# Kernel optimization log

Hardware: AMD Instinct MI355X
Metric: run time of the kernel (lower is better)

## Reference

```python
"""Hybrid autoregressive decoder trunk of DEPTH post-norm (DeepNorm) layers.

Each layer is one mixer sub-layer made of three parallel head groups that all read
the same layer input (the previous layer's LayerNorm output):
  A: gated short convolution (width-3 depthwise, LFM2/Hymba style), 1/4 of mixing width
  B: sliding-window (128) grouped-query attention with learned per-head sinks, NoPE, 1/2
  C: Griffin RG-LRU after a width-4 causal depthwise conv, 1/4
One combined input projection produces every branch input and a SiLU gate path per branch.
Each branch output is RMS-normalised, multiplied by SiLU(gate), concatenated over head groups
and sent through one output projection; then x <- LayerNorm(alpha * x + out).

Inputs : x (BATCH, SEQ, D_MODEL) float32; per-layer parameters stacked on a leading DEPTH axis.
Output : (BATCH, SEQ, D_MODEL).
"""
import jax
import jax.numpy as jnp
from jax import lax
import numpy as np

D_MODEL = 4096
BATCH = 4
SEQ = 2048
DEPTH = 4

W_A = D_MODEL // 4
W_B = D_MODEL // 2
W_C = D_MODEL // 4
D_MIX = W_A + W_B + W_C
HEAD_DIM = 64
N_Q_HEADS = W_B // HEAD_DIM
KV_GROUP = 8
N_KV_HEADS = N_Q_HEADS // KV_GROUP
KV_W = N_KV_HEADS * HEAD_DIM
WINDOW = 128
BLOCK = 128
CONV_A = 3
CONV_C = 4
N_RG_HEADS = 8
RG_BLOCK = W_C // N_RG_HEADS
RG_C = 8.0
IN_W = 4 * W_A + (W_B + 2 * KV_W + W_B) + 2 * W_C
DEEPNORM_ALPHA = (2.0 * DEPTH) ** 0.25
DEEPNORM_BETA = (8.0 * DEPTH) ** -0.25
LN_EPS = 1e-5
RMS_EPS = 1e-6
NEG_INF = -1e30


def layer_norm(x, g, b):
    xf = x.astype(jnp.float32)
    mu = xf.mean(-1, keepdims=True)
    var = jnp.mean(jnp.square(xf - mu), -1, keepdims=True)
    y = (xf - mu) * lax.rsqrt(var + LN_EPS) * g.astype(jnp.float32) + b.astype(jnp.float32)
    return y.astype(x.dtype)


def rms_norm(x, g):
    xf = x.astype(jnp.float32)
    y = xf * lax.rsqrt(jnp.mean(xf * xf, -1, keepdims=True) + RMS_EPS) * g.astype(jnp.float32)
    return y.astype(x.dtype)


def causal_depthwise_conv(u, w):
    K = w.shape[0]
    S = u.shape[1]
    up = jnp.pad(u, ((0, 0), (K - 1, 0), (0, 0)))
    y = up[:, 0:S] * w[0]
    for k in range(1, K):
        y = y + up[:, k:k + S] * w[k]
    return y


def sliding_window_attention(q, k, v, sinks):
    B, S = q.shape[0], q.shape[1]
    nb = S // BLOCK
    qb = q.reshape(B, nb, BLOCK, N_KV_HEADS, KV_GROUP, HEAD_DIM)

    def with_prev(t):
        tb = t.reshape(B, nb, BLOCK, N_KV_HEADS, HEAD_DIM)
        prev = jnp.pad(tb, ((0, 0), (1, 0), (0, 0), (0, 0), (0, 0)))[:, :-1]
        return jnp.concatenate([prev, tb], axis=2)

    kk = with_prev(k)
    vv = with_prev(v)
    s = jnp.einsum("bnqhgd,bnkhd->bnhgqk", qb, kk).astype(jnp.float32) * (HEAD_DIM ** -0.5)
    qi = jnp.arange(BLOCK)[:, None]
    kj = jnp.arange(2 * BLOCK)[None, :]
    dist = qi + BLOCK - kj
    band = (dist >= 0) & (dist < WINDOW)
    blk = jnp.arange(nb)[:, None, None]
    valid = band[None] & ((blk > 0) | (kj[None] >= BLOCK))
    s = jnp.where(valid[None, :, None, None], s, NEG_INF)
    sink = sinks.astype(jnp.float32).reshape(N_KV_HEADS, KV_GROUP)[None, None, :, :, None, None]
    m = jnp.maximum(s.max(-1, keepdims=True), sink)
    p = jnp.exp(s - m)
    p = p / (p.sum(-1, keepdims=True) + jnp.exp(sink - m))
    o = jnp.einsum("bnhgqk,bnkhd->bnqhgd", p.astype(v.dtype), vv)
    return o.reshape(B, S, N_Q_HEADS * HEAD_DIM)


def rg_lru(xc, w_r, b_r, w_i, b_i, lam):
    B, S, _ = xc.shape
    xh = xc.reshape(B, S, N_RG_HEADS, RG_BLOCK)
    r = jax.nn.sigmoid(jnp.einsum("bshi,hij->bshj", xh, w_r).reshape(B, S, W_C) + b_r)
    i = jax.nn.sigmoid(jnp.einsum("bshi,hij->bshj", xh, w_i).reshape(B, S, W_C) + b_i)
    log_a = RG_C * r.astype(jnp.float32) * jax.nn.log_sigmoid(lam.astype(jnp.float32))
    a = jnp.exp(log_a)
    u = jnp.sqrt(-jnp.expm1(2.0 * log_a)) * (i * xc).astype(jnp.float32)

    def combine(c1, c2):
        a1, b1 = c1
        a2, b2 = c2
        return a1 * a2, a2 * b1 + b2

    _, hs = lax.associative_scan(combine, (a, u), axis=1)
    return hs.astype(xc.dtype)


def hybrid_layer(x, w_in, conv_a_w, sinks, conv_c_w, conv_c_b, gate_r_w, gate_r_b,
                 gate_i_w, gate_i_b, rg_lambda, norm_a, norm_b, norm_c, w_out, ln_g, ln_b):
    B, S, _ = x.shape
    h = jnp.einsum("bsd,de->bse", x, w_in)
    sizes = [W_A, W_A, W_A, W_A, W_B, KV_W, KV_W, W_B, W_C, W_C]
    offs = np.cumsum(sizes)[:-1].tolist()
    a_b, a_c, a_x, a_g, q, k, v, b_g, c_x, c_g = jnp.split(h, offs, axis=-1)
    y_a = a_b * causal_depthwise_conv(a_c * a_x, conv_a_w)
    y_b = sliding_window_attention(q.reshape(B, S, N_Q_HEADS, HEAD_DIM),
                                   k.reshape(B, S, N_KV_HEADS, HEAD_DIM),
                                   v.reshape(B, S, N_KV_HEADS, HEAD_DIM), sinks)
    xc = causal_depthwise_conv(c_x, conv_c_w) + conv_c_b
    y_c = rg_lru(xc, gate_r_w, gate_r_b, gate_i_w, gate_i_b, rg_lambda)
    mix = jnp.concatenate([rms_norm(y_a, norm_a) * jax.nn.silu(a_g),
                           rms_norm(y_b, norm_b) * jax.nn.silu(b_g),
                           rms_norm(y_c, norm_c) * jax.nn.silu(c_g)], axis=-1)
    out = jnp.einsum("bse,ed->bsd", mix, w_out)
    return layer_norm(DEEPNORM_ALPHA * x + out, ln_g, ln_b)


def setup_inputs(seed: int = 0) -> dict:
    key = jax.random.key(seed)
    ks = jax.random.split(key, 20)
    f32 = jnp.float32
    x = jax.random.normal(ks[0], (BATCH, SEQ, D_MODEL), f32)
    w_in = jax.random.normal(ks[1], (DEPTH, D_MODEL, IN_W), f32) * D_MODEL ** -0.5
    conv_a_w = jax.random.normal(ks[2], (DEPTH, CONV_A, W_A), f32) * CONV_A ** -0.5
    sinks = jax.random.normal(ks[3], (DEPTH, N_Q_HEADS), f32) * 0.5
    conv_c_w = jax.random.normal(ks[4], (DEPTH, CONV_C, W_C), f32) * CONV_C ** -0.5
    conv_c_b = jax.random.normal(ks[5], (DEPTH, W_C), f32) * 0.01
    gate_r_w = jax.random.normal(ks[6], (DEPTH, N_RG_HEADS, RG_BLOCK, RG_BLOCK), f32) * RG_BLOCK ** -0.5
    gate_r_b = jax.random.normal(ks[7], (DEPTH, W_C), f32) * 0.01
    gate_i_w = jax.random.normal(ks[8], (DEPTH, N_RG_HEADS, RG_BLOCK, RG_BLOCK), f32) * RG_BLOCK ** -0.5
    gate_i_b = jax.random.normal(ks[9], (DEPTH, W_C), f32) * 0.01
    a_pow_c = jax.random.uniform(ks[10], (DEPTH, W_C), f32, minval=0.9, maxval=0.999)
    a0 = a_pow_c ** (1.0 / RG_C)
    rg_lambda = jnp.log(a0) - jnp.log1p(-a0)
    norm_a = 1.0 + 0.01 * jax.random.normal(ks[11], (DEPTH, W_A), f32)
    norm_b = 1.0 + 0.01 * jax.random.normal(ks[12], (DEPTH, W_B), f32)
    norm_c = 1.0 + 0.01 * jax.random.normal(ks[13], (DEPTH, W_C), f32)
    w_out = jax.random.normal(ks[14], (DEPTH, D_MIX, D_MODEL), f32) * (D_MIX ** -0.5) * DEEPNORM_BETA
    ln_g = 1.0 + 0.01 * jax.random.normal(ks[15], (DEPTH, D_MODEL), f32)
    ln_b = 0.01 * jax.random.normal(ks[16], (DEPTH, D_MODEL), f32)
    return {"x": x, "w_in": w_in, "conv_a_w": conv_a_w, "sinks": sinks,
            "conv_c_w": conv_c_w, "conv_c_b": conv_c_b,
            "gate_r_w": gate_r_w, "gate_r_b": gate_r_b,
            "gate_i_w": gate_i_w, "gate_i_b": gate_i_b, "rg_lambda": rg_lambda,
            "norm_a": norm_a, "norm_b": norm_b, "norm_c": norm_c,
            "w_out": w_out, "ln_g": ln_g, "ln_b": ln_b}


def reference(x, w_in, conv_a_w, sinks, conv_c_w, conv_c_b, gate_r_w, gate_r_b,
              gate_i_w, gate_i_b, rg_lambda, norm_a, norm_b, norm_c, w_out, ln_g, ln_b):
    for l in range(DEPTH):
        x = hybrid_layer(x, w_in[l], conv_a_w[l], sinks[l], conv_c_w[l], conv_c_b[l],
                         gate_r_w[l], gate_r_b[l], gate_i_w[l], gate_i_b[l], rg_lambda[l],
                         norm_a[l], norm_b[l], norm_c[l], w_out[l], ln_g[l], ln_b[l])
    return x
```

## Files before the change

kernel.hip:

```cpp
#include <hip/hip_runtime.h>
#include <cstdio>
#include <cstdint>
namespace pg8 {
#define PG8_LAS __attribute__((address_space(3)))
typedef unsigned short bf16_t;
typedef short bf16x8 __attribute__((ext_vector_type(8)));
typedef float f32x4 __attribute__((ext_vector_type(4)));
typedef float f32x2 __attribute__((ext_vector_type(2)));
typedef unsigned u32x4 __attribute__((ext_vector_type(4)));
constexpr int BM = 256, BK = 64, HALF = 128, HTB = HALF * BK * 2  , STAGE_BYTES = 8 * HTB, NXCD = 8, WGM = 8;

__host__ __device__ __forceinline__ int lds_byte(int r, int c) { const int st = (r >> 4) * 2 + (c >> 5), rr = r & 15, cc = c & 31, ob = rr * 64 + cc * 2; return st * 1024 + (ob ^ (((ob >> 9) & 1) << 5)); }
__host__ __device__ __forceinline__ void stage_rc(int b, int& R, int& C) { const int st = b / 1024, sb = b % 1024, swz = sb ^ (((sb >> 9) & 1) << 5); R = (st >> 1) * 16 + swz / 64; C = (st & 1) * 32 + (swz % 64) / 2; }
__host__ __device__ __forceinline__ int perm32(int rho) { const int n = rho >> 4, i = rho & 15; return 8 * (i >> 2) + 4 * n + (i & 3); }

struct Unit { int pm, pn; };
struct Gemm { const bf16_t* A; const bf16_t* Bt; int M, N, K, ld; };

struct StaticOrder {
    int nM, nN, nwg, G, c;
    __host__ __device__ void init(int M, int N, int G_, int c_) { nM = M / BM; nN = N / BM; nwg = nM * nN; G = G_; c = c_; }
    __host__ __device__ bool next(int i, Unit& u) const {
        const long L = (long)i * G + c; if (L >= nwg) return false;
        int wgid = (int)L; { const int q = nwg / NXCD, r = nwg % NXCD, xcd = wgid % NXCD, off = wgid / NXCD; wgid = (xcd < r ? xcd * (q + 1) : r * (q + 1) + (xcd - r) * q) + off; }
        const int nig = WGM * nN, gid = wgid / nig, fm = gid * WGM, gsz = (nM - fm) < WGM ? (nM - fm) : WGM;
        u.pm = fm + ((wgid % nig) % gsz); u.pn = (wgid % nig) / gsz; return true;
    }
    __device__ __forceinline__ void a_ready(const Unit&) const {}
    __device__ __forceinline__ void done(const Unit&) const {}
};

struct OneUnit {
    int pm, pn, has;
    __host__ __device__ bool next(int i, Unit& u) const { if (i != 0 || !has) return false; u.pm = pm; u.pn = pn; return true; }
    __device__ __forceinline__ void a_ready(const Unit&) const {}
    __device__ __forceinline__ void done(const Unit&) const {}
};

__device__ __forceinline__ void fx_add(unsigned long long* p, float v) { atomicAdd(p, (unsigned long long)__float2ll_rn(v * 4294967296.f)); }
__device__ __forceinline__ float fx_get(const unsigned long long* p) { return (float)(long long)(*p) * 2.3283064365386963e-10f; }
__device__ __forceinline__ unsigned cvt_pk_bf16(float lo, float hi) { unsigned r; asm volatile("v_cvt_pk_bf16_f32 %0, %1, %2" : "=v"(r) : "v"(lo), "v"(hi)); return r; }

constexpr int TBL_ROW = 131072 + 2048;
constexpr int TBL_COL = TBL_ROW + 6 * 256 * 8;
struct EpiBf16LN {
    static constexpr bool PERM = true, AFTER_DRAIN = false, KSCALE = false;
    bf16_t* O; int ldc, pad;
    __device__ __forceinline__ void operator()(const f32x4 (&acc)[2][2][4][2], const Unit& u, int wr, int wc, int fr, int fq, int ui, PG8_LAS unsigned char* lds) const {
        const int row0 = u.pm * BM + wr * 64 + fr; const int col0 = u.pn * BM + wc * 32 + 8 * fq;
        const PG8_LAS f32x2* rt = (const PG8_LAS f32x2*)(lds + TBL_ROW) + ui * 256 + wr * 64 + fr;
        const PG8_LAS f32x4* ct = (const PG8_LAS f32x4*)(lds + TBL_COL + (ui * 256 + wc * 32 + 8 * fq) * 8);
        f32x4 cq[2][2][2];
#pragma unroll
        for (int bj = 0; bj < 2; ++bj)
#pragma unroll
            for (int n = 0; n < 2; ++n) { cq[bj][n][0] = ct[(bj * HALF + 4 * n) / 2]; cq[bj][n][1] = ct[(bj * HALF + 4 * n) / 2 + 1]; }
#pragma unroll
        for (int ai = 0; ai < 2; ++ai)
#pragma unroll
            for (int m = 0; m < 4; ++m) { bf16_t* rowp = O + (size_t)(row0 + ai * HALF + m * 16) * ldc + col0; const f32x2 ms = rt[ai * HALF + m * 16]; const float mu = ms.x, rs = ms.y;
#pragma unroll
                for (int bj = 0; bj < 2; ++bj) { float o[8];
#pragma unroll
                    for (int n = 0; n < 2; ++n) { const f32x4 v = acc[ai][bj][m][n];
                        o[4 * n + 0] = rs * (v[0] - mu * cq[bj][n][0][0]) + cq[bj][n][0][1]; o[4 * n + 1] = rs * (v[1] - mu * cq[bj][n][0][2]) + cq[bj][n][0][3];
                        o[4 * n + 2] = rs * (v[2] - mu * cq[bj][n][1][0]) + cq[bj][n][1][1]; o[4 * n + 3] = rs * (v[3] - mu * cq[bj][n][1][2]) + cq[bj][n][1][3]; }
                    u32x4 w; w.x = cvt_pk_bf16(o[0], o[1]); w.y = cvt_pk_bf16(o[2], o[3]); w.z = cvt_pk_bf16(o[4], o[5]); w.w = cvt_pk_bf16(o[6], o[7]);
                    *(u32x4*)(rowp + bj * HALF) = w; } }
    }
};
struct EpiResLN {
    static constexpr bool PERM = true, AFTER_DRAIN = false, KSCALE = true;
    static constexpr int KS1 = 16, KS2 = 48;
    bf16_t* Yb; unsigned long long* st; float alpha; int ldb;
    __device__ __forceinline__ void kscale(f32x4 (&acc)[2][2][4][2], int ui, int which, int wr, int fr, PG8_LAS unsigned char* lds) const {
        const PG8_LAS f32x4* tbl = (const PG8_LAS f32x4*)(lds + TBL_ROW) + ui * 256 + wr * 64 + fr;
#pragma unroll
        for (int ai = 0; ai < 2; ++ai)
#pragma unroll
            for (int m = 0; m < 4; ++m) { const f32x4 fv = tbl[ai * HALF + m * 16]; const float f = which ? fv[1] : fv[0];
#pragma unroll
                for (int bj = 0; bj < 2; ++bj)
#pragma unroll
                    for (int n = 0; n < 2; ++n) acc[ai][bj][m][n] = acc[ai][bj][m][n] * f; }
    }
    static __device__ __forceinline__ float lo16(unsigned w) { return __builtin_bit_cast(float, w << 16); }
    static __device__ __forceinline__ float hi16(unsigned w) { return __builtin_bit_cast(float, w & 0xffff0000u); }
    __device__ __forceinline__ void operator()(const f32x4 (&acc)[2][2][4][2], const Unit& u, int wr, int wc, int fr, int fq, int ui, PG8_LAS unsigned char* lds) const {
        const int row0 = u.pm * BM + wr * 64 + fr, col0 = u.pn * BM + wc * 32 + 8 * fq;
        const PG8_LAS f32x4* rt = (const PG8_LAS f32x4*)(lds + TBL_ROW) + ui * 256 + wr * 64 + fr;
        const PG8_LAS f32x4* ct = (const PG8_LAS f32x4*)(lds + TBL_COL + (ui * 256 + wc * 32 + 8 * fq) * 8);
        u32x4 A0[4][2];
#define EPI_LOAD(buf, stg) do { _Pragma("unroll") for (int bj_ = 0; bj_ < 2; ++bj_) { const int row_ = row0 + ((stg) >> 2) * HALF + ((stg) & 3) * 16; \
            A0[buf][bj_] = *(const u32x4*)(Yb + (size_t)row_ * ldb + col0 + bj_ * HALF); } } while (0)
        EPI_LOAD(0, 0); EPI_LOAD(1, 1); EPI_LOAD(2, 2);
        float sq[2][2];
#pragma unroll
        for (int stg = 0; stg < 8; ++stg) {
            const int ai = stg >> 2, m = stg & 3, mi = m & 1;
            if (stg + 3 < 8) { if (((stg + 3) & 3) == 0) EPI_LOAD(0, stg + 3); else if (((stg + 3) & 3) == 1) EPI_LOAD(1, stg + 3); else if (((stg + 3) & 3) == 2) EPI_LOAD(2, stg + 3); else EPI_LOAD(3, stg + 3); }
            asm volatile("" ::: "memory");
            { const int row = row0 + ai * HALF + m * 16; const f32x4 tv = rt[ai * HALF + m * 16]; const float mu = tv[2], rs = tv[3];
                float s = 0.f, q = 0.f;
#pragma unroll
                for (int bj = 0; bj < 2; ++bj) { const size_t oh = (size_t)row * ldb + col0 + bj * HALF;
                    const u32x4 w0 = ((stg & 3) == 0) ? A0[0][bj] : (((stg & 3) == 1) ? A0[1][bj] : (((stg & 3) == 2) ? A0[2][bj] : A0[3][bj]));
                    float xr[8];
#pragma unroll
                    for (int j = 0; j < 4; ++j) { const float ye = lo16(w0[j]), yo = hi16(w0[j]);
                        const f32x4 gb = ct[(bj * HALF) / 2 + j];
                        xr[2 * j] = (ye - mu) * rs * gb[0] + gb[1]; xr[2 * j + 1] = (yo - mu) * rs * gb[2] + gb[3]; }
                    float y[8];
#pragma unroll
                    for (int j = 0; j < 4; ++j) { y[j] = xr[j] * alpha + acc[ai][bj][m][0][j]; y[4 + j] = xr[4 + j] * alpha + acc[ai][bj][m][1][j]; }
#pragma unroll
                    for (int j = 0; j < 8; ++j) { s += y[j]; q += y[j] * y[j]; }
                    u32x4 hn;
#pragma unroll
                    for (int j = 0; j < 4; ++j) hn[j] = cvt_pk_bf16(y[2 * j], y[2 * j + 1]);
                    *(u32x4*)(Yb + oh) = hn; }
                s += __shfl_xor(s, 16); s += __shfl_xor(s, 32); q += __shfl_xor(q, 16); q += __shfl_xor(q, 32);
// ... 195 lines not shown
};

__device__ __forceinline__ XcdBarrier xcd_barrier_post(unsigned* bar, volatile LAS unsigned* st) {
    XcdBarrier b; b.bar = bar; b.x = xb_xcc_id(); b.st = st;
    if (threadIdx.x == 0) (void)xb_add(&bar[XB_XCNT(b.x)], 1u);
    return b;
}
__device__ __forceinline__ void xcd_barrier_complete(unsigned* bar, unsigned x, unsigned& nloc, unsigned& nx) {
    const unsigned G = gridDim.x * gridDim.y * gridDim.z;
    unsigned sum, cnt, mine, sp = 0u;
    for (;;) {
        sum = 0u; cnt = 0u; mine = 0u;
#pragma unroll
        for (unsigned j = 0; j < 16; ++j) { const unsigned c = xb_ld(&bar[XB_XCNT(j)]); sum += c; cnt += (c > 0u) ? 1u : 0u; mine = (j == x) ? c : mine; }
        if (sum == G) break;
        __builtin_amdgcn_s_sleep(1);
        if ((++sp & 255u) == 0u) { if (xb_ld(&bar[XB_TMO])) break; if (sp > XB_SPIN_CAP) { atomicAdd(&bar[XB_TMO], 1u); break; } }
    }
    nloc = mine > 0u ? mine : 1u; nx = cnt > 0u ? cnt : 1u;
}

__device__ __forceinline__ void xcd_barrier(const XcdBarrier& b) {
    asm volatile("s_waitcnt vmcnt(0)" ::: "memory");
    __syncthreads();
    if (threadIdx.x == 0) {
        unsigned* bar = b.bar;
        __builtin_amdgcn_s_waitcnt(0);
        unsigned nloc = b.st[0], nx = b.st[1];
        if (nloc == 0u) { xcd_barrier_complete(bar, b.x, nloc, nx); b.st[0] = nloc; b.st[1] = nx; }
        const unsigned old = xb_add(&bar[XB_XSUB(b.x)], 1u);
        const unsigned gen = old / nloc;
        if (old + 1u == (gen + 1u) * nloc) {
            __builtin_amdgcn_fence(__ATOMIC_RELEASE, "agent");
            asm volatile("s_waitcnt vmcnt(0)" ::: "memory");
            const unsigned og = xb_add(&bar[XB_TOP], 1u);
            const unsigned tg = og / nx;
            if (og + 1u == (tg + 1u) * nx) xb_add(&bar[XB_TOPGEN], 1u);
            else XB_SPIN(xb_ld(&bar[XB_TOPGEN]) == tg, bar);
            __builtin_amdgcn_fence(__ATOMIC_ACQUIRE, "agent");
            xb_add(&bar[XB_XGEN(b.x)], 1u);
            asm volatile("s_waitcnt vmcnt(0)" ::: "memory");
        } else {
            XB_SPIN(xb_ld(&bar[XB_XGEN(b.x)]) == gen, bar);
            __builtin_amdgcn_fence(__ATOMIC_ACQUIRE, "agent");
            asm volatile("s_waitcnt vmcnt(0)" ::: "memory");
        }
    }
    __syncthreads();
}
constexpr int NWAVES = 8, NTHR = 512;
constexpr int LDS_MISC = 131072 + 320, LDS_BYTES = 163840;
#define VM_WAIT() asm volatile("s_waitcnt vmcnt(0)" ::: "memory")

template <bool KPERM, bool GFOLD> __device__ __forceinline__ void convert_task(const float* __restrict__ W, bf16* __restrict__ WT, int ldt, int N, LAS float* scr, int nb, int kb0, int nkb, int lane,
                                                                               const float* __restrict__ gvec, const float* __restrict__ bvec, fx_t* __restrict__ Gout, fx_t* __restrict__ Bout) {
    const int n0 = 64 * nb, c = lane & 7, nr = lane >> 3;
    const __amdgpu_buffer_rsrc_t rsW = __builtin_amdgcn_make_buffer_rsrc((void*)W, (short)0, 0x7ffffff0, 0x00020000);
    float gacc[8], bacc[8];
#pragma unroll
    for (int j = 0; j < 8; ++j) { gacc[j] = 0.f; bacc[j] = 0.f; }
    for (int kb = kb0; kb < kb0 + nkb; ++kb) {
        const int k0 = 64 * kb;
        const int ks = KPERM ? (k0 < 1024 ? k0 + 3072 : (k0 < 3072 ? k0 : k0 - 3072)) : k0;
        const int kr = lane >> 4, cq = lane & 15;
        const int voff = (kr * N + 4 * cq) * 4;
        f32x4 r[16];
#pragma unroll
        for (int i = 0; i < 16; ++i) r[i] = __builtin_bit_cast(f32x4, __builtin_amdgcn_raw_buffer_load_b128(rsW, voff, ((ks + 4 * i) * N + n0) * 4, 2));
#pragma unroll
        for (int i = 0; i < 16; ++i) { const int row = 4 * i + kr; *(LAS f32x4*)(scr + row * 64 + ((4 * cq) ^ (8 * (row >> 3)))) = r[i]; }
        LDS_WAIT();
        float gk[8], bk[8];
        if (GFOLD) { const f32x4 g0 = *(const f32x4*)(gvec + k0 + 8 * c), g1 = *(const f32x4*)(gvec + k0 + 8 * c + 4), b0 = *(const f32x4*)(bvec + k0 + 8 * c), b1 = *(const f32x4*)(bvec + k0 + 8 * c + 4);
#pragma unroll
            for (int e = 0; e < 4; ++e) { gk[e] = g0[e]; gk[4 + e] = g1[e]; bk[e] = b0[e]; bk[4 + e] = b1[e]; } }
#pragma unroll
        for (int j = 0; j < 8; ++j) { const int n = nr + 8 * j; const LAS float* s = scr + (8 * c) * 64 + (n ^ (8 * c));
            float v[8];
#pragma unroll
            for (int e = 0; e < 8; ++e) { v[e] = s[e * 64]; if (GFOLD) { bacc[j] += bk[e] * v[e]; v[e] *= gk[e]; } }
            v4u o; o.x = pk2(v[0], v[1]); o.y = pk2(v[2], v[3]); o.z = pk2(v[4], v[5]); o.w = pk2(v[6], v[7]);
            *(v4u*)(WT + (size_t)(n0 + n) * ldt + k0 + 8 * c) = o;
            if (GFOLD) gacc[j] += ((bflo(o.x) + bfhi(o.x)) + (bflo(o.y) + bfhi(o.y))) + ((bflo(o.z) + bfhi(o.z)) + (bflo(o.w) + bfhi(o.w))); }
        LDS_WAIT();
    }
    if (GFOLD) {
#pragma unroll
        for (int j = 0; j < 8; ++j) { float gp = gacc[j], bp = bacc[j];
            gp += __shfl_xor(gp, 1); gp += __shfl_xor(gp, 2); gp += __shfl_xor(gp, 4); bp += __shfl_xor(bp, 1); bp += __shfl_xor(bp, 2); bp += __shfl_xor(bp, 4);
            if (c == 0) { pg8::fx_add(Gout + n0 + nr + 8 * j, gp); pg8::fx_add(Bout + n0 + nr + 8 * j, bp); } } }
}
constexpr int CV_NK = 2, CV_KQ = DM / 64 / CV_NK, CV_T_IN = (INW / 64) * CV_KQ, CV_T_OUT = (DM / 64) * CV_KQ, CV_T_L = CV_T_IN + CV_T_OUT;
__device__ __forceinline__ void convert_layer(const float* __restrict__ w_in, const float* __restrict__ w_out, const float* __restrict__ ln_g, const float* __restrict__ ln_b, unsigned char* ws, int ll, LAS float* scr, int wv, int nwv, int lane) {
    for (int r = wv; r < CV_T_L; r += nwv) {
        if (r < CV_T_IN) { const int kq = r % CV_KQ, nb = r / CV_KQ;
            if (ll == 0) convert_task<false, false>(w_in, (bf16*)(ws + WS_WIN), LDK, INW, scr, nb, kq * CV_NK, CV_NK, lane, nullptr, nullptr, nullptr, nullptr);
            else convert_task<false, true>(w_in + (size_t)ll * DM * INW, (bf16*)(ws + WS_WIN) + (size_t)ll * WIN_L, LDK, INW, scr, nb, kq * CV_NK, CV_NK, lane, ln_g + (size_t)(ll - 1) * DM, ln_b + (size_t)(ll - 1) * DM,
                                                (fx_t*)(ws + WS_CTL + CTL_GV) + (size_t)ll * INW, (fx_t*)(ws + WS_CTL + CTL_BV) + (size_t)ll * INW); }
        else { const int r2 = r - CV_T_IN, kq = r2 % CV_KQ, nb = r2 / CV_KQ;
            convert_task<true, false>(w_out + (size_t)ll * DMIX * DM, (bf16*)(ws + WS_WOUT) + (size_t)ll * WOUT_L, LDK, DM, scr, nb, kq * CV_NK, CV_NK, lane, nullptr, nullptr, nullptr, nullptr); }
    }
}

__device__ __forceinline__ void branch_a_pair(const bf16* __restrict__ h, const float* __restrict__ cw, const float* __restrict__ nrm, bf16* __restrict__ mix, int t0, int lane) {
    const int s0 = t0 % SEQ;
    const bf16* hr = h + (size_t)t0 * INW;
    float y[2][16], ss[2] = {0.f, 0.f}; v4u agk[2][2];
#pragma unroll
    for (int j = 0; j < 2; ++j) {
        const int ch0 = j * 512 + lane * 8;
        v4u cr[4], xr[4], ab[2];
#pragma unroll
        for (int i = 0; i < 4; ++i) { cr[i] = (v4u){0u, 0u, 0u, 0u}; xr[i] = (v4u){0u, 0u, 0u, 0u};
            if (i >= 2 || s0 > 0) { cr[i] = *(const v4u*)(hr + (long)(i - 2) * INW + OFF_AC + ch0); xr[i] = *(const v4u*)(hr + (long)(i - 2) * INW + OFF_AX + ch0); } }
#pragma unroll
        for (int i = 0; i < 2; ++i) { ab[i] = *(const v4u*)(hr + (size_t)i * INW + OFF_AB + ch0); agk[i][j] = *(const v4u*)(hr + (size_t)i * INW + OFF_AG + ch0); }
        float w0[8], w1[8], w2[8];
        { const f32x4 a0 = *(const f32x4*)(cw + ch0), a1 = *(const f32x4*)(cw + ch0 + 4), b0 = *(const f32x4*)(cw + 1024 + ch0), b1 = *(const f32x4*)(cw + 1024 + ch0 + 4),
                      c0 = *(const f32x4*)(cw + 2048 + ch0), c1 = *(const f32x4*)(cw + 2048 + ch0 + 4);
#pragma unroll
          for (int e = 0; e < 4; ++e) { w0[e] = a0[e]; w0[4 + e] = a1[e]; w1[e] = b0[e]; w1[4 + e] = b1[e]; w2[e] = c0[e]; w2[4 + e] = c1[e]; } }
        float p[4][8];
#pragma unroll
        for (int i = 0; i < 4; ++i)
#pragma unroll
            for (int e = 0; e < 8; ++e) { const int w = e >> 1; p[i][e] = (e & 1) ? bfhi(cr[i][w]) * bfhi(xr[i][w]) : bflo(cr[i][w]) * bflo(xr[i][w]); }
#pragma unroll
        for (int i = 0; i < 2; ++i)
#pragma unroll
            for (int e = 0; e < 8; ++e) { const int w = e >> 1;
                const float cv = w0[e] * p[i][e] + w1[e] * p[i + 1][e] + w2[e] * p[i + 2][e];
                const float yv = ((e & 1) ? bfhi(ab[i][w]) : bflo(ab[i][w])) * cv; y[i][j * 8 + e] = yv; ss[i] += yv * yv; }
    }
#pragma unroll
    for (int i = 0; i < 2; ++i) { const float rstd = rsqrtf(wave_sum(ss[i]) * (1.f / WA) + RMS_EPS);
#pragma unroll
        for (int j = 0; j < 2; ++j) { const int ch0 = j * 512 + lane * 8; const f32x4 n0 = *(const f32x4*)(nrm + ch0), n1 = *(const f32x4*)(nrm + ch0 + 4); const v4u ag = agk[i][j]; float ov[8];
#pragma unroll
            for (int e = 0; e < 8; ++e) { const int w = e >> 1; ov[e] = y[i][j * 8 + e] * rstd * ((e < 4) ? n0[e & 3] : n1[e & 3]) * silu((e & 1) ? bfhi(ag[w]) : bflo(ag[w])); }
            v4u o; o.x = pk2(ov[0], ov[1]); o.y = pk2(ov[2], ov[3]); o.z = pk2(ov[4], ov[5]); o.w = pk2(ov[6], ov[7]);
            *(v4u*)(mix + (size_t)(t0 + i) * LDK + MIX_A + ch0) = o; } }
}
typedef short s16x8 __attribute__((ext_vector_type(8)));
typedef float f32x16 __attribute__((ext_vector_type(16)));
typedef __bf16 bf16x2_t __attribute__((ext_vector_type(2)));
typedef float f32x2_t __attribute__((ext_vector_type(2)));
__device__ __forceinline__ unsigned cvtpk(float lo, float hi) { const f32x2_t v = {lo, hi}; return __builtin_bit_cast(unsigned, __builtin_convertvector(v, bf16x2_t)); }
constexpr int ATT_KROW = 144, ATT_VROW = 520, ATT_K_OFF = 0, ATT_V_OFF = 256 * ATT_KROW;
__device__ __forceinline__ void attn_unit(const bf16* __restrict__ h, const float* __restrict__ sinks, const float* __restrict__ nrm, bf16* __restrict__ mix, fx_t* __restrict__ ssb, LAS unsigned char* lds, int task, const int tid) {
    const int n = task & 15, kvh = (task >> 4) & 3, b = task >> 6;
    const int lane = tid & 63, wave = tid >> 6;
    for (int pc = tid; pc < 2048; pc += NTHR) {
        const int j = pc >> 3, q = pc & 7, pos = 128 * n - 128 + j;
        v4u kv = {0u, 0u, 0u, 0u}, vv = {0u, 0u, 0u, 0u};
        if (pos >= 0) { const bf16* row = h + (size_t)(b * SEQ + pos) * INW; kv = *(const v4u*)(row + OFF_K + kvh * 64 + 8 * q); vv = *(const v4u*)(row + OFF_V + kvh * 64 + 8 * q); }
        *(LAS v4u*)(lds + ATT_K_OFF + j * ATT_KROW + 16 * q) = kv;
        LAS unsigned short* vt = (LAS unsigned short*)(lds + ATT_V_OFF) + (8 * q) * (ATT_VROW / 2) + j;
#pragma unroll
        for (int e = 0; e < 8; ++e) vt[e * (ATT_VROW / 2)] = (unsigned short)((e & 1) ? (vv[e >> 1] >> 16) : (vv[e >> 1] & 0xffffu));
    }
    __syncthreads();
    const int hq = kvh * 8 + wave; const float sink = sinks[hq];
    const int r = lane & 31, hh = lane >> 5; const bool first_blk = (n == 0);
    constexpr float LOG2E = 1.44269504088896341f, SC = 0.125f * LOG2E;
    const size_t tq0 = (size_t)b * SEQ + 128 * n + r;
    s16x8 qf[4];
    { const bf16* hrow = h + tq0 * INW;
#pragma unroll
      for (int s = 0; s < 4; ++s) qf[s] = *(const s16x8*)(hrow + OFF_Q + hq * 64 + 8 * hh + 16 * s); }
#pragma unroll 1
    for (int qs = 0; qs < 4; ++qs) {
        const size_t t = tq0 + 32 * qs;
        s16x8 qn[4]; v2u gw[2][4];
        { const bf16* hrow = h + (t + (qs < 3 ? 32 : 0)) * INW;
#pragma unroll
          for (int s = 0; s < 4; ++s) qn[s] = *(const s16x8*)(hrow + OFF_Q + hq * 64 + 8 * hh + 16 * s);
          const bf16* grow = h + t * INW;
#pragma unroll
          for (int dt = 0; dt < 2; ++dt)
// ... 160 lines not shown
#pragma unroll
        for (int i = 0; i < RG_TOK / 8; ++i) { const int row = wave * (RG_TOK / 8) + i;
            const v2u hw = *(const LAS v2u*)(lds + RG_HP_OFF + row * RG_HP_ROW + 8 * lane);
            const float y0 = bflo(hw.x) + bfhi(hw.x) * c0, y1 = bflo(hw.y) + bfhi(hw.y) * c1;
            ssq[i] = y0 * y0 + y1 * y1;
            *(unsigned*)(mix + (tb + i) * LDK + MIX_C + hd * 128 + 2 * lane) = cvtpk(y0 * n0 * silu(bflo(gwv[i])), y1 * n1 * silu(bfhi(gwv[i]))); }
#pragma unroll
        for (int st = 0; st < 4; ++st) { const int hm = 8 >> st, bit = 1 << st;
            const bool up = (lane & bit) != 0;
#pragma unroll
            for (int k = 0; k < hm; ++k) { const float mine = up ? ssq[k + hm] : ssq[k], other = up ? ssq[k] : ssq[k + hm]; ssq[k] = mine + __shfl_xor(other, bit); } }
        float tot = ssq[0]; tot += __shfl_xor(tot, 16); tot += __shfl_xor(tot, 32);
        if (lane < 16) { const int row = 8 * (lane & 1) + 4 * ((lane >> 1) & 1) + 2 * ((lane >> 2) & 1) + ((lane >> 3) & 1); pg8::fx_add(ssc + tb + row, tot); }
    }
    __syncthreads();
}
__device__ __forceinline__ void final_ln_token(const bf16* __restrict__ yb, const fx_t* __restrict__ st, const float* __restrict__ g, const float* __restrict__ bta, float* __restrict__ xo, int t, int lane) {
    const float s = pg8::fx_get(st + 2 * (size_t)t), q = pg8::fx_get(st + 2 * (size_t)t + 1);
    const float mean = s * (1.f / DM), rstd = rsqrtf(fmaxf(q * (1.f / DM) - mean * mean, 0.f) + LN_EPS);
#pragma unroll
    for (int j = 0; j < 8; ++j) { const int cc = 8 * (lane + 64 * j);
        const v4u hw = *(const v4u*)(yb + (size_t)t * LDK + cc);
        const f32x4 g0 = *(const f32x4*)(g + cc), g1 = *(const f32x4*)(g + cc + 4), b0 = *(const f32x4*)(bta + cc), b1 = *(const f32x4*)(bta + cc + 4);
        f32x4 o0, o1;
        o0[0] = (bflo(hw[0]) - mean) * rstd * g0[0] + b0[0]; o0[1] = (bfhi(hw[0]) - mean) * rstd * g0[1] + b0[1];
        o0[2] = (bflo(hw[1]) - mean) * rstd * g0[2] + b0[2]; o0[3] = (bfhi(hw[1]) - mean) * rstd * g0[3] + b0[3];
        o1[0] = (bflo(hw[2]) - mean) * rstd * g1[0] + b1[0]; o1[1] = (bfhi(hw[2]) - mean) * rstd * g1[1] + b1[1];
        o1[2] = (bflo(hw[3]) - mean) * rstd * g1[2] + b1[2]; o1[3] = (bfhi(hw[3]) - mean) * rstd * g1[3] + b1[3];
        __builtin_nontemporal_store(o0, (f32x4*)(xo + (size_t)t * DM + cc)); __builtin_nontemporal_store(o1, (f32x4*)(xo + (size_t)t * DM + cc + 4)); }
}

struct Args { const float* in[17]; float* out; unsigned char* ws; };
#define KA_AS __attribute__((address_space(4)))
#define AIN(k) (*(const float* const KA_AS*)(ka_ + 8 * (k)))
#define AOUT (*(float* const KA_AS*)(ka_ + 8 * 17))
#define AWS (*(unsigned char* const KA_AS*)(ka_ + 8 * 18))
#define TZ_INIT() const KA_AS unsigned char* ka_ = (const KA_AS unsigned char*)__builtin_amdgcn_kernarg_segment_ptr(); asm volatile("" : "+s"(ka_)); int lz = l_; asm volatile("" : "+s"(lz)); const int l = lz; (void)l; int tz = threadIdx.x; asm volatile("" : "+v"(tz)); const int tid = tz, lane = tz & 63, wave = __builtin_amdgcn_readfirstlane(tz >> 6); const int G = gridDim.x, gw = blockIdx.x * NWAVES + wave, NGW = G * NWAVES; (void)tid; (void)lane; (void)gw; (void)NGW
__global__ void __launch_bounds__(NTHR, 2) fwd(Args args) {
    extern __shared__ __attribute__((aligned(16))) unsigned char lds_raw[];
    LAS unsigned char* lds = (LAS unsigned char*)lds_raw;
    volatile LAS unsigned* MISC = (volatile LAS unsigned*)(lds + LDS_MISC);
    for (int u = threadIdx.x; u < (LDS_BYTES - 131072) / 4; u += NTHR) ((LAS unsigned*)(lds + 131072))[u] = 0u;
    __syncthreads();
    (void)xcd_barrier_post((unsigned*)(args.ws + WS_CTL) + 4096, MISC + 8);
#define GRID_BARRIER() do { XcdBarrier b_; b_.bar = (unsigned*)(args.ws + WS_CTL) + 4096; b_.x = xb_xcc_id(); b_.st = (volatile LAS unsigned*)(lds + LDS_MISC) + 8; xcd_barrier(b_); } while (0)
#define WSP(T, off) ((T*)(AWS + (off)))

    {
        const int l_ = 0; TZ_INIT();
        LAS float* scr = (LAS float*)(lds + wave * 16384);
        for (int ll = 0; ll < DEPTH; ++ll) convert_layer(AIN(1), AIN(14), AIN(15), AIN(16), AWS, ll, scr, gw, NGW, lane);
        for (int it = gw; it < DEPTH * 2 * 8 * 2; it += NGW) {
            const int nb = it & 1, hd = (it >> 1) & 7, gate = (it >> 4) & 1, ll = it >> 5;
            convert_task<false, false>(AIN(gate ? 8 : 6) + ((size_t)ll * 8 + hd) * 128 * 128, WSP(bf16, WS_WG) + (((size_t)ll * 2 + gate) * 8 + hd) * 128 * 128, 128, 128, scr, nb, 0, 2, lane, nullptr, nullptr, nullptr, nullptr); }
        const float* x = AIN(0); bf16* xb = WSP(bf16, WS_XB);
        { const size_t total = (size_t)M * DM / 8, S = (size_t)G * NTHR;
          for (size_t i = (size_t)blockIdx.x * NTHR + tid; i < total; i += 4 * S) {
            f32x4 a[4], b[4];
#pragma unroll
            for (int u = 0; u < 4; ++u) { const size_t iu = i + u * S; if (iu < total) { a[u] = __builtin_nontemporal_load((const f32x4*)x + 2 * iu); b[u] = __builtin_nontemporal_load((const f32x4*)x + 2 * iu + 1); } }
#pragma unroll
            for (int u = 0; u < 4; ++u) { const size_t iu = i + u * S; if (iu < total) {
                v4u o; o.x = pk2(a[u][0], a[u][1]); o.y = pk2(a[u][2], a[u][3]); o.z = pk2(b[u][0], b[u][1]); o.w = pk2(b[u][2], b[u][3]);
                const size_t row = iu / (DM / 8), cc = iu % (DM / 8);
                *(v4u*)(xb + row * LDK + 8 * cc) = o; } } } }
    }
    GRID_BARRIER();
    for (int l_ = 0; l_ < DEPTH; ++l_) {
#define GEMM1_TABLES(S_) do { const fx_t* stp = WSP(fx_t, WS_CTL + CTL_ST) + (size_t)(l > 0 ? l - 1 : 0) * M * 2; const fx_t* Gv = WSP(fx_t, WS_CTL + CTL_GV) + (size_t)l * INW; const fx_t* Bvv = WSP(fx_t, WS_CTL + CTL_BV) + (size_t)l * INW; \
            _Pragma("unroll") for (int i = 0; i < 6; ++i) { pg8::Unit u; if ((S_).next(i, u)) { \
                if (tid < 256) { float mu = 0.f, rs = 1.f; \
                    if (l > 0) { const float s = pg8::fx_get(stp + 2 * (size_t)(u.pm * 256 + tid)), q = pg8::fx_get(stp + 2 * (size_t)(u.pm * 256 + tid) + 1); mu = s * (1.f / DM); rs = rsqrtf(fmaxf(q * (1.f / DM) - mu * mu, 0.f) + LN_EPS); } \
                    ((LAS pg8::f32x2*)(lds + pg8::TBL_ROW))[i * 256 + tid] = (pg8::f32x2){mu, rs}; } \
                else { const int cidx = u.pn * 256 + tid - 256; float gg = 0.f, bb = 0.f; if (l > 0) { gg = pg8::fx_get(Gv + cidx); bb = pg8::fx_get(Bvv + cidx); } \
                    ((LAS pg8::f32x2*)(lds + pg8::TBL_COL))[i * 256 + tid - 256] = (pg8::f32x2){gg, bb}; } } } } while (0)
        { TZ_INIT();
          pg8::Gemm g; g.A = WSP(bf16, WS_XB); g.Bt = WSP(bf16, WS_WIN) + (size_t)l * WIN_L; g.M = M; g.N = INW - 512; g.K = DM; g.ld = LDK; pg8::EpiBf16LN E; E.O = WSP(bf16, WS_H); E.ldc = INW; E.pad = 0;
          pg8::StaticOrder S; S.init(M, INW - 512, G, (int)blockIdx.x);
          auto pre = [&]() { GEMM1_TABLES(S); };
          pg8::gemm_phase<pg8::EpiBf16LN, pg8::StaticOrder, true, true>(lds, g, S, E, tid, pre); }
        GRID_BARRIER();
        { TZ_INIT();
          pg8::Gemm g; g.A = WSP(bf16, WS_XB); g.Bt = WSP(bf16, WS_WIN) + (size_t)l * WIN_L; g.M = M; g.N = INW; g.K = DM; g.ld = LDK; pg8::EpiBf16LN E; E.O = WSP(bf16, WS_H); E.ldc = INW; E.pad = 0;
          pg8::OneUnit S; { const int bx = (int)blockIdx.x, x = bx & 7, idx = bx >> 3; S.has = (bx < 64) ? 1 : 0; S.pm = 4 * x + (idx >> 1); S.pn = (INW / 256 - 2) + (idx & 1); }
          if (S.has) { auto pre = [&]() { GEMM1_TABLES(S); }; pg8::gemm_phase<pg8::EpiBf16LN, pg8::OneUnit, false, true>(lds, g, S, E, tid, pre);
              VM_WAIT(); __syncthreads();
              if (tid == 0) { __builtin_amdgcn_fence(__ATOMIC_RELEASE, "agent"); VM_WAIT();
                  __hip_atomic_fetch_add(WSP(unsigned, WS_CTL + CTL_RF) + 64 * l + S.pm * 2 + (S.pn - (INW / 256 - 2)), 1u, __ATOMIC_RELAXED, __HIP_MEMORY_SCOPE_AGENT); } } }
#define Q_NEXT() do { if (tid == 0) *qw = __hip_atomic_fetch_add(qctr, 1u, __ATOMIC_RELAXED, __HIP_MEMORY_SCOPE_AGENT); __syncthreads(); tk = (int)__builtin_amdgcn_readfirstlane((int)*qw); __syncthreads(); } while (0)
        { TZ_INIT();
          unsigned* qctr = WSP(unsigned, WS_CTL + CTL_Q) + 64 * l; LAS unsigned* qw = (LAS unsigned*)(lds + LDS_MISC) + 16; int tk;
          fx_t* ssb = WSP(fx_t, WS_CTL + CTL_SS) + (size_t)(2 * l) * M;
          Q_NEXT();
          while (tk < 256) { attn_unit(WSP(bf16, WS_H), AIN(3) + (size_t)l * NQH, AIN(12) + (size_t)l * WB, WSP(bf16, WS_MIX), ssb, lds, tk, tid); Q_NEXT(); } }
        { TZ_INIT();
          unsigned* qctr = WSP(unsigned, WS_CTL + CTL_Q) + 64 * l; LAS unsigned* qw = (LAS unsigned*)(lds + LDS_MISC) + 16; int tk = (int)__builtin_amdgcn_readfirstlane((int)*qw);
          fx_t* ssc = WSP(fx_t, WS_CTL + CTL_SS) + (size_t)(2 * l + 1) * M;
          while (tk < 512) { const int r = tk - 256;
              rg_unit(WSP(bf16, WS_H), AIN(4) + (size_t)l * 4 * WC, AIN(5) + (size_t)l * WC, WSP(bf16, WS_WG) + (size_t)l * 2 * 8 * 128 * 128, AIN(7) + (size_t)l * WC, AIN(9) + (size_t)l * WC,
                      AIN(10) + (size_t)l * WC, AIN(13) + (size_t)l * WC, WSP(bf16, WS_MIX), ssc, WSP(unsigned long long, WS_CTL + CTL_GR), WSP(unsigned, WS_CTL) + 8, (unsigned)(l + 1), lds, r >> 4, r & 3, (r >> 2) & 3, tid);
              Q_NEXT(); } }
        { TZ_INIT();
          unsigned* qctr = WSP(unsigned, WS_CTL + CTL_Q) + 64 * l; LAS unsigned* qw = (LAS unsigned*)(lds + LDS_MISC) + 16; int tk = (int)__builtin_amdgcn_readfirstlane((int)*qw);
          while (tk < 768) { const int t0 = 32 * (tk - 512) + 4 * wave;
              branch_a_pair(WSP(bf16, WS_H), AIN(2) + (size_t)l * 3 * WA, AIN(11) + (size_t)l * WA, WSP(bf16, WS_MIX), t0, lane);
              branch_a_pair(WSP(bf16, WS_H), AIN(2) + (size_t)l * 3 * WA, AIN(11) + (size_t)l * WA, WSP(bf16, WS_MIX), t0 + 2, lane);
              Q_NEXT(); } }
// ... 51 lines not shown
```

Measured before the change: 4.049 ms.

## Fuse conv-branch gate product into input-projection GEMM epilogue via column permutation

The input-projection weight columns for the two multiplied branch-A streams are reordered during conversion so that matching 64-column blocks sit in the same 256-wide GEMM tile. The GEMM epilogue then multiplies the two halves and stores a single product stream instead of both. The downstream short-conv kernel loads one pre-multiplied input instead of two and skips the elementwise product. This cuts global stores and loads for that branch, but adds a permutation that the epilogue, the converter and the consumer offsets must all agree on.

After: 3.980 ms. No clear change (-1.7%).

```diff
diff --git a/kernel.hip b/kernel.hip
--- a/kernel.hip
+++ b/kernel.hip
@@ -48,6 +48,7 @@
     bf16_t* O; int ldc, pad;
     __device__ __forceinline__ void operator()(const f32x4 (&acc)[2][2][4][2], const Unit& u, int wr, int wc, int fr, int fq, int ui, PG8_LAS unsigned char* lds) const {
         const int row0 = u.pm * BM + wr * 64 + fr; const int col0 = u.pn * BM + wc * 32 + 8 * fq;
+        const bool prod = (u.pn >= 4) && (u.pn < 12); const int pcol = 1024 + (u.pn - 4) * HALF + wc * 32 + 8 * fq;
         const PG8_LAS f32x2* rt = (const PG8_LAS f32x2*)(lds + TBL_ROW) + ui * 256 + wr * 64 + fr;
         const PG8_LAS f32x4* ct = (const PG8_LAS f32x4*)(lds + TBL_COL + (ui * 256 + wc * 32 + 8 * fq) * 8);
         f32x4 cq[2][2][2];
@@ -58,15 +59,21 @@
 #pragma unroll
         for (int ai = 0; ai < 2; ++ai)
 #pragma unroll
-            for (int m = 0; m < 4; ++m) { bf16_t* rowp = O + (size_t)(row0 + ai * HALF + m * 16) * ldc + col0; const f32x2 ms = rt[ai * HALF + m * 16]; const float mu = ms.x, rs = ms.y;
-#pragma unroll
-                for (int bj = 0; bj < 2; ++bj) { float o[8];
+            for (int m = 0; m < 4; ++m) { bf16_t* rowp = O + (size_t)(row0 + ai * HALF + m * 16) * ldc; const f32x2 ms = rt[ai * HALF + m * 16]; const float mu = ms.x, rs = ms.y;
+                float o[2][8];
+#pragma unroll
+                for (int bj = 0; bj < 2; ++bj)
 #pragma unroll
                     for (int n = 0; n < 2; ++n) { const f32x4 v = acc[ai][bj][m][n];
-                        o[4 * n + 0] = rs * (v[0] - mu * cq[bj][n][0][0]) + cq[bj][n][0][1]; o[4 * n + 1] = rs * (v[1] - mu * cq[bj][n][0][2]) + cq[bj][n][0][3];
-                        o[4 * n + 2] = rs * (v[2] - mu * cq[bj][n][1][0]) + cq[bj][n][1][1]; o[4 * n + 3] = rs * (v[3] - mu * cq[bj][n][1][2]) + cq[bj][n][1][3]; }
-                    u32x4 w; w.x = cvt_pk_bf16(o[0], o[1]); w.y = cvt_pk_bf16(o[2], o[3]); w.z = cvt_pk_bf16(o[4], o[5]); w.w = cvt_pk_bf16(o[6], o[7]);
-                    *(u32x4*)(rowp + bj * HALF) = w; } }
+                        o[bj][4 * n + 0] = rs * (v[0] - mu * cq[bj][n][0][0]) + cq[bj][n][0][1]; o[bj][4 * n + 1] = rs * (v[1] - mu * cq[bj][n][0][2]) + cq[bj][n][0][3];
+                        o[bj][4 * n + 2] = rs * (v[2] - mu * cq[bj][n][1][0]) + cq[bj][n][1][1]; o[bj][4 * n + 3] = rs * (v[3] - mu * cq[bj][n][1][2]) + cq[bj][n][1][3]; }
+                if (prod) {
+                    u32x4 w; w.x = cvt_pk_bf16(o[0][0] * o[1][0], o[0][1] * o[1][1]); w.y = cvt_pk_bf16(o[0][2] * o[1][2], o[0][3] * o[1][3]); w.z = cvt_pk_bf16(o[0][4] * o[1][4], o[0][5] * o[1][5]); w.w = cvt_pk_bf16(o[0][6] * o[1][6], o[0][7] * o[1][7]);
+                    *(u32x4*)(rowp + pcol) = w;
+                } else {
+#pragma unroll
+                    for (int bj = 0; bj < 2; ++bj) { u32x4 w; w.x = cvt_pk_bf16(o[bj][0], o[bj][1]); w.y = cvt_pk_bf16(o[bj][2], o[bj][3]); w.z = cvt_pk_bf16(o[bj][4], o[bj][5]); w.w = cvt_pk_bf16(o[bj][6], o[bj][7]);
+                        *(u32x4*)(rowp + col0 + bj * HALF) = w; } } }
     }
 };
 struct EpiResLN {
@@ -368,9 +375,9 @@
 constexpr int LDS_MISC = 131072 + 320, LDS_BYTES = 163840;
 #define VM_WAIT() asm volatile("s_waitcnt vmcnt(0)" ::: "memory")
 
-template <bool KPERM, bool GFOLD> __device__ __forceinline__ void convert_task(const float* __restrict__ W, bf16* __restrict__ WT, int ldt, int N, LAS float* scr, int nb, int kb0, int nkb, int lane,
+template <bool KPERM, bool GFOLD> __device__ __forceinline__ void convert_task(const float* __restrict__ W, bf16* __restrict__ WT, int ldt, int N, LAS float* scr, int nb, int nbd, int kb0, int nkb, int lane,
                                                                                const float* __restrict__ gvec, const float* __restrict__ bvec, fx_t* __restrict__ Gout, fx_t* __restrict__ Bout) {
-    const int n0 = 64 * nb, c = lane & 7, nr = lane >> 3;
+    const int n0 = 64 * nb, n0d = 64 * nbd, c = lane & 7, nr = lane >> 3;
     const __amdgpu_buffer_rsrc_t rsW = __builtin_amdgcn_make_buffer_rsrc((void*)W, (short)0, 0x7ffffff0, 0x00020000);
     float gacc[8], bacc[8];
 #pragma unroll
@@ -396,7 +403,7 @@
 #pragma unroll
             for (int e = 0; e < 8; ++e) { v[e] = s[e * 64]; if (GFOLD) { bacc[j] += bk[e] * v[e]; v[e] *= gk[e]; } }
             v4u o; o.x = pk2(v[0], v[1]); o.y = pk2(v[2], v[3]); o.z = pk2(v[4], v[5]); o.w = pk2(v[6], v[7]);
-            *(v4u*)(WT + (size_t)(n0 + n) * ldt + k0 + 8 * c) = o;
+            *(v4u*)(WT + (size_t)(n0d + n) * ldt + k0 + 8 * c) = o;
             if (GFOLD) gacc[j] += ((bflo(o.x) + bfhi(o.x)) + (bflo(o.y) + bfhi(o.y))) + ((bflo(o.z) + bfhi(o.z)) + (bflo(o.w) + bfhi(o.w))); }
         LDS_WAIT();
     }
@@ -404,17 +411,18 @@
 #pragma unroll
         for (int j = 0; j < 8; ++j) { float gp = gacc[j], bp = bacc[j];
             gp += __shfl_xor(gp, 1); gp += __shfl_xor(gp, 2); gp += __shfl_xor(gp, 4); bp += __shfl_xor(bp, 1); bp += __shfl_xor(bp, 2); bp += __shfl_xor(bp, 4);
-            if (c == 0) { pg8::fx_add(Gout + n0 + nr + 8 * j, gp); pg8::fx_add(Bout + n0 + nr + 8 * j, bp); } } }
-}
+            if (c == 0) { pg8::fx_add(Gout + n0d + nr + 8 * j, gp); pg8::fx_add(Bout + n0d + nr + 8 * j, bp); } } }
+}
+__device__ __forceinline__ int win_dst_block(int nb) { return (nb >= 16 && nb < 32) ? 16 + 4 * ((nb - 16) >> 1) + ((nb - 16) & 1) : ((nb >= 32 && nb < 48) ? 18 + 4 * ((nb - 32) >> 1) + ((nb - 32) & 1) : nb); }
 constexpr int CV_NK = 2, CV_KQ = DM / 64 / CV_NK, CV_T_IN = (INW / 64) * CV_KQ, CV_T_OUT = (DM / 64) * CV_KQ, CV_T_L = CV_T_IN + CV_T_OUT;
 __device__ __forceinline__ void convert_layer(const float* __restrict__ w_in, const float* __restrict__ w_out, const float* __restrict__ ln_g, const float* __restrict__ ln_b, unsigned char* ws, int ll, LAS float* scr, int wv, int nwv, int lane) {
     for (int r = wv; r < CV_T_L; r += nwv) {
         if (r < CV_T_IN) { const int kq = r % CV_KQ, nb = r / CV_KQ;
-            if (ll == 0) convert_task<false, false>(w_in, (bf16*)(ws + WS_WIN), LDK, INW, scr, nb, kq * CV_NK, CV_NK, lane, nullptr, nullptr, nullptr, nullptr);
-            else convert_task<false, true>(w_in + (size_t)ll * DM * INW, (bf16*)(ws + WS_WIN) + (size_t)ll * WIN_L, LDK, INW, scr, nb, kq * CV_NK, CV_NK, lane, ln_g + (size_t)(ll - 1) * DM, ln_b + (size_t)(ll - 1) * DM,
+            if (ll == 0) convert_task<false, false>(w_in, (bf16*)(ws + WS_WIN), LDK, INW, scr, nb, win_dst_block(nb), kq * CV_NK, CV_NK, lane, nullptr, nullptr, nullptr, nullptr);
+            else convert_task<false, true>(w_in + (size_t)ll * DM * INW, (bf16*)(ws + WS_WIN) + (size_t)ll * WIN_L, LDK, INW, scr, nb, win_dst_block(nb), kq * CV_NK, CV_NK, lane, ln_g + (size_t)(ll - 1) * DM, ln_b + (size_t)(ll - 1) * DM,
                                                 (fx_t*)(ws + WS_CTL + CTL_GV) + (size_t)ll * INW, (fx_t*)(ws + WS_CTL + CTL_BV) + (size_t)ll * INW); }
         else { const int r2 = r - CV_T_IN, kq = r2 % CV_KQ, nb = r2 / CV_KQ;
-            convert_task<true, false>(w_out + (size_t)ll * DMIX * DM, (bf16*)(ws + WS_WOUT) + (size_t)ll * WOUT_L, LDK, DM, scr, nb, kq * CV_NK, CV_NK, lane, nullptr, nullptr, nullptr, nullptr); }
+            convert_task<true, false>(w_out + (size_t)ll * DMIX * DM, (bf16*)(ws + WS_WOUT) + (size_t)ll * WOUT_L, LDK, DM, scr, nb, nb, kq * CV_NK, CV_NK, lane, nullptr, nullptr, nullptr, nullptr); }
     }
 }
 
@@ -425,10 +433,10 @@
 #pragma unroll
     for (int j = 0; j < 2; ++j) {
         const int ch0 = j * 512 + lane * 8;
-        v4u cr[4], xr[4], ab[2];
-#pragma unroll
-        for (int i = 0; i < 4; ++i) { cr[i] = (v4u){0u, 0u, 0u, 0u}; xr[i] = (v4u){0u, 0u, 0u, 0u};
-            if (i >= 2 || s0 > 0) { cr[i] = *(const v4u*)(hr + (long)(i - 2) * INW + OFF_AC + ch0); xr[i] = *(const v4u*)(hr + (long)(i - 2) * INW + OFF_AX + ch0); } }
+        v4u ur[4], ab[2];
+#pragma unroll
+        for (int i = 0; i < 4; ++i) { ur[i] = (v4u){0u, 0u, 0u, 0u};
+            if (i >= 2 || s0 > 0) ur[i] = *(const v4u*)(hr + (long)(i - 2) * INW + OFF_AC + ch0); }
 #pragma unroll
         for (int i = 0; i < 2; ++i) { ab[i] = *(const v4u*)(hr + (size_t)i * INW + OFF_AB + ch0); agk[i][j] = *(const v4u*)(hr + (size_t)i * INW + OFF_AG + ch0); }
         float w0[8], w1[8], w2[8];
@@ -440,7 +448,7 @@
 #pragma unroll
         for (int i = 0; i < 4; ++i)
 #pragma unroll
-            for (int e = 0; e < 8; ++e) { const int w = e >> 1; p[i][e] = (e & 1) ? bfhi(cr[i][w]) * bfhi(xr[i][w]) : bflo(cr[i][w]) * bflo(xr[i][w]); }
+            for (int e = 0; e < 8; ++e) { const int w = e >> 1; p[i][e] = (e & 1) ? bfhi(ur[i][w]) : bflo(ur[i][w]); }
 #pragma unroll
         for (int i = 0; i < 2; ++i)
 #pragma unroll
@@ -707,7 +715,7 @@
         for (int ll = 0; ll < DEPTH; ++ll) convert_layer(AIN(1), AIN(14), AIN(15), AIN(16), AWS, ll, scr, gw, NGW, lane);
         for (int it = gw; it < DEPTH * 2 * 8 * 2; it += NGW) {
             const int nb = it & 1, hd = (it >> 1) & 7, gate = (it >> 4) & 1, ll = it >> 5;
-            convert_task<false, false>(AIN(gate ? 8 : 6) + ((size_t)ll * 8 + hd) * 128 * 128, WSP(bf16, WS_WG) + (((size_t)ll * 2 + gate) * 8 + hd) * 128 * 128, 128, 128, scr, nb, 0, 2, lane, nullptr, nullptr, nullptr, nullptr); }
+            convert_task<false, false>(AIN(gate ? 8 : 6) + ((size_t)ll * 8 + hd) * 128 * 128, WSP(bf16, WS_WG) + (((size_t)ll * 2 + gate) * 8 + hd) * 128 * 128, 128, 128, scr, nb, nb, 0, 2, lane, nullptr, nullptr, nullptr, nullptr); }
         const float* x = AIN(0); bf16* xb = WSP(bf16, WS_XB);
         { const size_t total = (size_t)M * DM / 8, S = (size_t)G * NTHR;
           for (size_t i = (size_t)blockIdx.x * NTHR + tid; i < total; i += 4 * S) {
```
